# Kernel tuning notes

Measured on AMD Instinct MI355X. Metric: run time of the kernel, lower is better.

Reference implementation:

```python
"""Hybrid interleaved decoder trunk (2 layers) with adaLN conditioning.

Layer i uses token mixer (i mod 2):
  mixer 0: short gated convolution (LFM2 / Hymba style), Mamba-widened with a SiLU gate path
           y = W_out( silu(z) * B * conv3( C * xin ) ),  [B, C, xin, z] = W_in h
  mixer 1: chunked causal spatial-gating MLP (gMLP style), Mamba-widened with a SiLU gate path
           [u, v] = gelu(W_in h), v <- LayerNorm(v), s = u * (tril(W_s) v + b_s) per 128-chunk per group
           y = W_out( silu(z) * s )
Each sub-layer: shift, scale, gate = Linear(silu(c));  h = RMSNorm(x)*(1+scale)+shift;  x += gate * mixer(h).
Final RMSNorm.

Inputs:  x (BATCH, SEQ, D_MODEL) f32, c (BATCH, D_MODEL) f32, plus parameters.
Output:  (BATCH, SEQ, D_MODEL).
"""
import jax, jax.numpy as jnp
from jax import lax

D_MODEL = 1024
BATCH = 4
SEQ = 8192
DEPTH = 2

N_MIXERS = 2
EXPAND = 2
D_INNER = EXPAND * D_MODEL
CONV_WIDTH = 3
CHUNK = 128
GMLP_GROUPS = 8
GROUP_WIDTH = D_INNER // GMLP_GROUPS
N_CONV_LAYERS = (DEPTH + 1) // 2
N_GMLP_LAYERS = DEPTH // 2
RMS_EPS = 1e-6
LN_EPS = 1e-5


def rms_norm(x, g):
    xf = x.astype(jnp.float32)
    y = xf * lax.rsqrt(jnp.mean(xf * xf, axis=-1, keepdims=True) + RMS_EPS)
    return (y * g.astype(jnp.float32)).astype(x.dtype)


def layer_norm(x, g, b):
    xf = x.astype(jnp.float32)
    mu = jnp.mean(xf, axis=-1, keepdims=True)
    var = jnp.mean(jnp.square(xf - mu), axis=-1, keepdims=True)
    y = (xf - mu) * lax.rsqrt(var + LN_EPS)
    return (y * g.astype(jnp.float32) + b.astype(jnp.float32)).astype(x.dtype)


def short_conv_mixer(h, w_in, conv_w, conv_b, w_out):
    seq = h.shape[1]
    proj = h @ w_in
    b_gate, c_gate, xin, z = jnp.split(proj, 4, axis=-1)
    cx = c_gate * xin
    padded = jnp.pad(cx, ((0, 0), (CONV_WIDTH - 1, 0), (0, 0)))
    conv = conv_b + conv_w[CONV_WIDTH - 1] * cx
    for k in range(CONV_WIDTH - 1):
        conv = conv + conv_w[k] * padded[:, k:k + seq]
    y = jax.nn.silu(z) * b_gate * conv
    return y @ w_out


def chunked_gmlp_mixer(h, w_in, ln_g, ln_b, w_s, b_s, w_out):
    bsz, seq, _ = h.shape
    proj = h @ w_in
    uv, z = proj[..., :2 * D_INNER], proj[..., 2 * D_INNER:]
    u, v = jnp.split(jax.nn.gelu(uv, approximate=False), 2, axis=-1)
    v = layer_norm(v, ln_g, ln_b)
    n_chunks = seq // CHUNK
    v = v.reshape(bsz, n_chunks, CHUNK, GMLP_GROUPS, GROUP_WIDTH)
    causal = jnp.tril(jnp.ones((CHUNK, CHUNK), dtype=bool))
    w = jnp.where(causal[None], w_s, jnp.zeros_like(w_s)).astype(v.dtype)
    mixed = jnp.einsum('gts,bnsgc->bntgc', w, v)
    mixed = mixed + jnp.transpose(b_s)[None, None, :, :, None].astype(v.dtype)
    s = u * mixed.reshape(bsz, seq, D_INNER)
    y = jax.nn.silu(z) * s
    return y @ w_out


def setup_inputs(seed: int = 0) -> dict:
    key = jax.random.key(seed)
    ks = jax.random.split(key, 20)
    nrm = jax.random.normal
    d, e = D_MODEL, D_INNER
    return {
        "x": nrm(ks[0], (BATCH, SEQ, d), jnp.float32),
        "c": nrm(ks[1], (BATCH, d), jnp.float32),
        "mod_w": nrm(ks[2], (DEPTH, d, 3 * d), jnp.float32) * (0.5 * d ** -0.5),
        "mod_b": nrm(ks[3], (DEPTH, 3 * d), jnp.float32) * 0.02,
        "norm_g": 1.0 + 0.05 * nrm(ks[4], (DEPTH, d), jnp.float32),
        "a_w_in": nrm(ks[5], (N_CONV_LAYERS, d, 4 * e), jnp.float32) * d ** -0.5,
        "a_conv_w": nrm(ks[6], (N_CONV_LAYERS, CONV_WIDTH, e), jnp.float32) * CONV_WIDTH ** -0.5,
        "a_conv_b": nrm(ks[7], (N_CONV_LAYERS, e), jnp.float32) * 0.02,
        "a_w_out": nrm(ks[8], (N_CONV_LAYERS, e, d), jnp.float32) * e ** -0.5,
        "b_w_in": nrm(ks[9], (N_GMLP_LAYERS, d, 3 * e), jnp.float32) * d ** -0.5,
        "b_ln_g": 1.0 + 0.05 * nrm(ks[10], (N_GMLP_LAYERS, e), jnp.float32),
        "b_ln_b": 0.02 * nrm(ks[11], (N_GMLP_LAYERS, e), jnp.float32),
        "b_w_s": nrm(ks[12], (N_GMLP_LAYERS, GMLP_GROUPS, CHUNK, CHUNK), jnp.float32) * CHUNK ** -0.5,
        "b_b_s": 1.0 + 0.1 * nrm(ks[13], (N_GMLP_LAYERS, GMLP_GROUPS, CHUNK), jnp.float32),
        "b_w_out": nrm(ks[14], (N_GMLP_LAYERS, e, d), jnp.float32) * e ** -0.5,
        "final_g": 1.0 + 0.05 * nrm(ks[15], (d,), jnp.float32),
    }


def reference(x, c, mod_w, mod_b, norm_g, a_w_in, a_conv_w, a_conv_b, a_w_out,
              b_w_in, b_ln_g, b_ln_b, b_w_s, b_b_s, b_w_out, final_g):
    c_act = jax.nn.silu(c)
    for i in range(DEPTH):
        mod = c_act @ mod_w[i] + mod_b[i]
        shift, scale, gate = jnp.split(mod[:, None, :], 3, axis=-1)
        h = rms_norm(x, norm_g[i]) * (1.0 + scale) + shift
        j = i // N_MIXERS
        if i % N_MIXERS == 0:
            branch = short_conv_mixer(h, a_w_in[j], a_conv_w[j], a_conv_b[j], a_w_out[j])
        else:
            branch = chunked_gmlp_mixer(h, b_w_in[j], b_ln_g[j], b_ln_b[j],
                                        b_w_s[j], b_b_s[j], b_w_out[j])
        x = x + gate * branch
    return rms_norm(x, final_g)
```

## Files before the change

kernel.hip:

```cpp
#include <hip/hip_runtime.h>
#include <hip/hip_cooperative_groups.h>
#include <cstdio>
#include <cstdint>
namespace cg = cooperative_groups;

#define LAS __attribute__((address_space(3)))
typedef unsigned short bf16_t;
typedef short bf16x8 __attribute__((ext_vector_type(8)));
typedef float f32x4 __attribute__((ext_vector_type(4)));
typedef float f32x2 __attribute__((ext_vector_type(2)));
typedef unsigned u32x4 __attribute__((ext_vector_type(4)));
typedef unsigned u32x2 __attribute__((ext_vector_type(2)));

constexpr int DM = 1024, NB = 4, SEQ = 8192, DE = 2048, MT = NB * SEQ;
constexpr float RMS_EPS = 1e-6f, LN_EPS = 1e-5f;
constexpr int YP = DE + 64;

constexpr size_t MiB = 1u << 20;
constexpr size_t WS_CTL = 0, CTL_ZERO_BYTES = 256 * 1024;
constexpr size_t WS_MOD = 128 * 1024;
constexpr size_t WS_PART = 46 * MiB;
constexpr size_t WS_XS = 2 * MiB;
constexpr size_t WS_HG = 3 * MiB, WS_GG = 5 * MiB, WS_PC = 7 * MiB;
constexpr size_t WS_WS = 9 * MiB;
constexpr size_t WS_W1 = 10 * MiB;
constexpr size_t WS_W2 = 26 * MiB;
constexpr size_t WS_W3 = 30 * MiB;
constexpr size_t WS_W4 = 42 * MiB;
constexpr size_t WS_H = 48 * MiB;
constexpr size_t WS_Y = 112 * MiB;
constexpr size_t WS_VT = 248 * MiB;
constexpr size_t WS_X1 = 376 * MiB;
constexpr size_t WS_END = 440 * MiB;

constexpr int STAGE_BYTES = 131072, EPI_OFF = 131072, LDS_BYTES = 147456;

constexpr int BM = 256, BK = 64, HALF = 128, HTB = HALF * BK * 2, NXCD = 8, WGM = 8;
__host__ __device__ __forceinline__ int lds_byte(int r, int c) { const int st = (r >> 4) * 2 + (c >> 5), rr = r & 15, cc = c & 31, ob = rr * 64 + cc * 2; return st * 1024 + (ob ^ (((ob >> 9) & 1) << 5)); }
__host__ __device__ __forceinline__ void stage_rc(int b, int& R, int& C) { const int st = b / 1024, sb = b % 1024, swz = sb ^ (((sb >> 9) & 1) << 5); R = (st >> 1) * 16 + swz / 64; C = (st & 1) * 32 + (swz % 64) / 2; }
__host__ __device__ __forceinline__ int perm32(int rho) { const int n = rho >> 4, i = rho & 15; return 8 * (i >> 2) + 4 * n + (i & 3); }

struct Unit { int pm, pn; };
struct GemmDesc { const bf16_t* A; const bf16_t* Bt; int K; size_t tstepA, hstepA, tstepB, hstepB; int nM, nN; int ldA, ldB; };

struct StaticOrder {
    int nM, nN, nwg, G, c;
    __device__ void init(int nM_, int nN_, int G_, int c_) { nM = nM_; nN = nN_; nwg = nM * nN; G = G_; c = c_; }
    __device__ bool next(int i, Unit& u) const {
        const long L = (long)i * G + c; if (L >= nwg) return false;
        int wgid = (int)L; { const int q = nwg / NXCD, r = nwg % NXCD, xcd = wgid % NXCD, off = wgid / NXCD; wgid = (xcd < r ? xcd * (q + 1) : r * (q + 1) + (xcd - r) * q) + off; }
        const int nig = WGM * nN, gid = wgid / nig, fm = gid * WGM, gsz = (nM - fm) < WGM ? (nM - fm) : WGM;
        u.pm = fm + ((wgid % nig) % gsz); u.pn = (wgid % nig) / gsz; return true;
    }
};

__device__ __forceinline__ unsigned cvt_pk_bf16(float lo, float hi) { unsigned r; asm volatile("v_cvt_pk_bf16_f32 %0, %1, %2" : "=v"(r) : "v"(lo), "v"(hi)); return r; }
__device__ __forceinline__ f32x2 gelu_pk(f32x2 v) {
    const f32x2 av = __builtin_elementwise_abs(v), d = av * 0.2316418882f + 1.0f;
    f32x2 t; t.x = __builtin_amdgcn_rcpf(d.x); t.y = __builtin_amdgcn_rcpf(d.y);
    f32x2 q = t * 0.5307027145f + (-0.7265760135f); q = q * t + 0.7107068705f; q = q * t + (-0.142248368f); q = q * t + 0.127414796f; q = q * t;
    const f32x2 s = (v * v) * (-0.72134752044f);
    f32x2 e; e.x = __builtin_amdgcn_exp2f(s.x); e.y = __builtin_amdgcn_exp2f(s.y);
    const f32x2 c = 0.5f - q * e;
    return av * c + v * 0.5f;
}
__device__ __forceinline__ f32x4 gelu4(f32x4 v) { const f32x2 a = gelu_pk((f32x2){v[0], v[1]}), b = gelu_pk((f32x2){v[2], v[3]}); return (f32x4){a.x, a.y, b.x, b.y}; }
__device__ __forceinline__ float silu1(float z) { return z * __builtin_amdgcn_rcpf(1.0f + __builtin_amdgcn_exp2f(-1.4426950408889634f * z)); }
__device__ __forceinline__ f32x2 silu2(f32x2 z) {
    const f32x2 a = z * (-1.4426950408889634f);
    f32x2 e; e.x = __builtin_amdgcn_exp2f(a.x); e.y = __builtin_amdgcn_exp2f(a.y);
    const f32x2 d = e + 1.0f;
    f32x2 r; r.x = __builtin_amdgcn_rcpf(d.x); r.y = __builtin_amdgcn_rcpf(d.y);
    return z * r;
}
__device__ __forceinline__ f32x4 silu4(f32x4 z) { const f32x2 a = silu2((f32x2){z[0], z[1]}), b = silu2((f32x2){z[2], z[3]}); return (f32x4){a.x, a.y, b.x, b.y}; }
#define EPI_BARRIER() do { asm volatile("s_waitcnt lgkmcnt(0)" ::: "memory"); __builtin_amdgcn_s_barrier(); asm volatile("" ::: "memory"); } while (0)


struct EpiConv {
    static __host__ __device__ __forceinline__ int brow(int R) { return ((R >> 4) & 1) * 2048 + (R >> 5) * 16 + (R & 15); }
    bf16_t* Y; const float* cw; const float* cb; float* HG; float* GG; float* PC;
    __device__ __forceinline__ void operator()(f32x4 (&acc)[2][2][4][2], const Unit& u, int wr, int wc, int fr, int fq, LAS unsigned char* lds, int tid) const {
        LAS float* halo = (LAS float*)(lds + EPI_OFF);
        const int jl = 16 * wc + 4 * fq, j = 64 * u.pn + jl;
#pragma unroll
        for (int ai = 0; ai < 2; ++ai)
#pragma unroll
            for (int m = 0; m < 4; ++m) {
                const f32x4 Bg = acc[ai][0][m][0], Cg = acc[ai][0][m][1], Xi = acc[ai][1][m][0], Z = acc[ai][1][m][1];
                const f32x4 cx = Cg * Xi, g = silu4(Z) * Bg;
                acc[ai][0][m][1] = cx; acc[ai][1][m][1] = g;
                const int G = ai * 8 + wr * 4 + m;
                if (fr >= 14) {
                    *(LAS f32x4*)(halo + (G * 2 + (fr - 14)) * 64 + jl) = cx;
                    if (G == 15) *(f32x4*)(HG + ((size_t)(u.pm * 2 + (fr - 14))) * 2048 + j) = cx;
                }
            }
        EPI_BARRIER();
        const f32x4 w0 = *(const f32x4*)(cw + j), w1 = *(const f32x4*)(cw + 2048 + j), w2 = *(const f32x4*)(cw + 4096 + j), cbv = *(const f32x4*)(cb + j);
#pragma unroll
        for (int ai = 0; ai < 2; ++ai)
#pragma unroll
            for (int m = 0; m < 4; ++m) {
                const int G = ai * 8 + wr * 4 + m;
                const f32x4 cx = acc[ai][0][m][1], g = acc[ai][1][m][1];
                f32x4 h1 = (f32x4){0.f, 0.f, 0.f, 0.f}, hB = h1;
                if (G > 0) { h1 = *(const LAS f32x4*)(halo + ((G - 1) * 2 + 1) * 64 + jl); hB = *(const LAS f32x4*)(halo + ((G - 1) * 2 + (fr < 1 ? 0 : 1)) * 64 + jl); }
                f32x4 p1, p2;
#pragma unroll
                for (int e = 0; e < 4; ++e) { p1[e] = __shfl_up(cx[e], 1, 16); p2[e] = __shfl_up(cx[e], 2, 16); }
                if (fr < 1) p1 = h1;
                if (fr < 2) p2 = hB;
                const f32x4 pc = cbv + w2 * cx + w1 * p1 + w0 * p2, yv = g * pc;
                const size_t row = (size_t)u.pm * 256 + 16 * G + fr;
                u32x2 w; w.x = cvt_pk_bf16(yv[0], yv[1]); w.y = cvt_pk_bf16(yv[2], yv[3]);
                *(u32x2*)(Y + row * YP + j) = w;
                if (G == 0 && fr < 2) { *(f32x4*)(GG + ((size_t)(u.pm * 2 + fr)) * 2048 + j) = g; *(f32x4*)(PC + ((size_t)(u.pm * 2 + fr)) * 2048 + j) = pc; }
            }
    }
};

struct EpiRes {
    static __host__ __device__ __forceinline__ int brow(int R) { return R; }
    const float* xin; float* out; const float* gate;
    __device__ __forceinline__ void operator()(f32x4 (&acc)[2][2][4][2], const Unit& u, int wr, int wc, int fr, int fq, LAS unsigned char* lds, int tid) const {
        const int row0 = u.pm * BM + wr * 64 + fr, col0 = u.pn * BM + wc * 32 + 4 * fq;
        const float* gp = gate + (size_t)(u.pm >> 5) * 3072 + col0;
        f32x4 gv[2][2];
#pragma unroll
        for (int bj = 0; bj < 2; ++bj)
#pragma unroll
            for (int n = 0; n < 2; ++n) gv[bj][n] = *(const f32x4*)(gp + bj * HALF + n * 16);
#pragma unroll
        for (int ai = 0; ai < 2; ++ai)
#pragma unroll
            for (int m = 0; m < 4; ++m) { const size_t off = (size_t)(row0 + ai * HALF + m * 16) * DM + col0;
#pragma unroll
                for (int bj = 0; bj < 2; ++bj)
#pragma unroll
                    for (int n = 0; n < 2; ++n) { const f32x4 xv = *(const f32x4*)(xin + off + bj * HALF + n * 16); *(f32x4*)(out + off + bj * HALF + n * 16) = xv + gv[bj][n] * acc[ai][bj][m][n]; }
                if (m & 1) asm volatile("" ::: "memory"); }
    }
};

template <int MODE> struct EpiResNorm {
    static __host__ __device__ __forceinline__ int brow(int R) { return (R & ~31) + perm32(R & 31); }
    const float* xin; float* out; bf16_t* Hn; const float* gate; const float* gam; const float* modl; float* XS; unsigned* cnt; bf16_t* X1;
    __device__ __forceinline__ void operator()(f32x4 (&acc)[2][2][4][2], const Unit& u_, int wr_, int wc_, int fr_, int fq_, LAS unsigned char* lds, int tid_) const {
        Unit u; u.pm = u_.pm; u.pn = u_.pn; asm volatile("" : "+s"(u.pm), "+s"(u.pn));
        int tid = tid_; asm volatile("" : "+v"(tid));
        const int wid = __builtin_amdgcn_readfirstlane(tid >> 6), wr = wid >> 2, wc = wid & 3, fr = tid & 15, fq = (tid >> 4) & 3;
        LAS float* P = (LAS float*)(lds + EPI_OFF);
        LAS float* S = (LAS float*)(lds + EPI_OFF + 4096);
        const int b = u.pm >> 5;
        const int row0 = u.pm * BM + wr * 64 + fr, col0 = u.pn * BM + wc * 32 + 8 * fq;
        {
            f32x4 gv[2][2];
#pragma unroll
            for (int bj = 0; bj < 2; ++bj)
#pragma unroll
                for (int n = 0; n < 2; ++n) gv[bj][n] = *(const f32x4*)(gate + (size_t)b * 3072 + col0 + bj * HALF + 4 * n);
            if (MODE == 0) {
#pragma unroll
            for (int ai = 0; ai < 2; ++ai) {
                f32x4 xt[4][2][2];
#pragma unroll
                for (int m = 0; m < 4; ++m) { const unsigned off = (unsigned)(row0 + ai * HALF + m * 16) * DM + col0;
#pragma unroll
                    for (int bj = 0; bj < 2; ++bj)
// ... 61 lines not shown
            unsigned sp = 0;
            while ((unsigned)__builtin_amdgcn_readfirstlane(__hip_atomic_load(cnt + 64 * u.pm, __ATOMIC_RELAXED, __HIP_MEMORY_SCOPE_AGENT)) < 16u) { __builtin_amdgcn_s_sleep(1); if (++sp > (1u << 20)) break; }
            __builtin_amdgcn_fence(__ATOMIC_ACQUIRE, "agent");
            asm volatile("s_waitcnt vmcnt(0)" ::: "memory");
        }
        EPI_BARRIER();
        if (wid < 4) { float t = 0.f;
#pragma unroll
            for (int p = 0; p < 4; ++p) t += __hip_atomic_load(XS + ((size_t)(u.pm * 4 + p)) * 256 + tid, __ATOMIC_RELAXED, __HIP_MEMORY_SCOPE_AGENT);
            S[tid] = 1.0f / sqrtf(t * (1.0f / DM) + RMS_EPS); }
        EPI_BARRIER();
#pragma unroll
        for (int bj = 0; bj < 2; ++bj) {
            f32x4 mul[2], sh[2];
#pragma unroll
            for (int n = 0; n < 2; ++n) { const int c = col0 + bj * HALF + 4 * n; const f32x4 gg = *(const f32x4*)(gam + c);
                if (MODE == 0) { const f32x4 sc = *(const f32x4*)(modl + (size_t)b * 3072 + 1024 + c); mul[n] = gg * (sc + 1.0f); sh[n] = *(const f32x4*)(modl + (size_t)b * 3072 + c); }
                else { mul[n] = gg; sh[n] = (f32x4){0.f, 0.f, 0.f, 0.f}; } }
#pragma unroll
            for (int ai = 0; ai < 2; ++ai)
#pragma unroll
                for (int m = 0; m < 4; ++m) { const int r = ai * HALF + wr * 64 + m * 16 + fr; const float rs = S[r]; const unsigned off = (unsigned)(u.pm * BM + r) * DM + col0 + bj * HALF;
                    const f32x4 o0 = acc[ai][bj][m][0] * rs * mul[0] + sh[0], o1 = acc[ai][bj][m][1] * rs * mul[1] + sh[1];
                    if (MODE == 0) { u32x4 w; w.x = cvt_pk_bf16(o0[0], o0[1]); w.y = cvt_pk_bf16(o0[2], o0[3]); w.z = cvt_pk_bf16(o1[0], o1[1]); w.w = cvt_pk_bf16(o1[2], o1[3]); *(u32x4*)(Hn + off) = w; }
                    else { *(f32x4*)(out + off) = o0; *(f32x4*)(out + off + 4) = o1; } }
            asm volatile("" ::: "memory");
        }
    }
};

__device__ __forceinline__ float row16_sum(float x) {
    x += __builtin_bit_cast(float, __builtin_amdgcn_update_dpp(0, __builtin_bit_cast(int, x), 0x128, 0xf, 0xf, true));
    x += __builtin_bit_cast(float, __builtin_amdgcn_update_dpp(0, __builtin_bit_cast(int, x), 0x124, 0xf, 0xf, true));
    x += __builtin_bit_cast(float, __builtin_amdgcn_update_dpp(0, __builtin_bit_cast(int, x), 0x122, 0xf, 0xf, true));
    x += __builtin_bit_cast(float, __builtin_amdgcn_update_dpp(0, __builtin_bit_cast(int, x), 0x121, 0xf, 0xf, true));
    return x;
}
struct EpiV {
    static __host__ __device__ __forceinline__ int brow(int R) { return (R & ~31) + perm32(R & 31); }
    bf16_t* VT; f32x2* PART;
    __device__ __forceinline__ void operator()(f32x4 (&acc)[2][2][4][2], const Unit& u, int wr, int wc, int fr, int fq, LAS unsigned char* lds, int tid) const {
        LAS float* red = (LAS float*)(lds + EPI_OFF);
#pragma unroll
        for (int bj = 0; bj < 2; ++bj) {
            const int chunk = 2 * u.pn + bj;
            f32x4 s0 = (f32x4){0.f, 0.f, 0.f, 0.f}, s1 = s0, q0 = s0, q1 = s0;
#pragma unroll
            for (int ai = 0; ai < 2; ++ai)
#pragma unroll
                for (int m = 0; m < 4; ++m) {
                    const int f = 256 * u.pm + 128 * ai + 64 * wr + 16 * m + fr;
                    const f32x4 v0 = gelu4(acc[ai][bj][m][0]), v1 = gelu4(acc[ai][bj][m][1]);
                    s0 += v0; s1 += v1; q0 += v0 * v0; q1 += v1 * v1;
                    u32x4 w; w.x = cvt_pk_bf16(v0[0], v0[1]); w.y = cvt_pk_bf16(v0[2], v0[3]); w.z = cvt_pk_bf16(v1[0], v1[1]); w.w = cvt_pk_bf16(v1[2], v1[3]);
                    *(u32x4*)(VT + ((size_t)chunk * 2048 + f) * 128 + 32 * wc + 8 * fq) = w;
                }
#pragma unroll
            for (int e = 0; e < 4; ++e) { s0[e] = row16_sum(s0[e]); s1[e] = row16_sum(s1[e]); q0[e] = row16_sum(q0[e]); q1[e] = row16_sum(q1[e]); }
            if (fr == 0) {
                LAS f32x4* rp = (LAS f32x4*)(red + ((size_t)((wr * 2 + bj) * 128) + 32 * wc + 8 * fq) * 2);
                rp[0] = (f32x4){s0[0], q0[0], s0[1], q0[1]}; rp[1] = (f32x4){s0[2], q0[2], s0[3], q0[3]};
                rp[2] = (f32x4){s1[0], q1[0], s1[1], q1[1]}; rp[3] = (f32x4){s1[2], q1[2], s1[3], q1[3]};
            }
        }
        EPI_BARRIER();
        if (tid < 256) { const LAS f32x2* r2 = (const LAS f32x2*)red; const int bj = tid >> 7, t = tid & 127;
            const f32x2 a = r2[(0 * 2 + bj) * 128 + t], b = r2[(1 * 2 + bj) * 128 + t];
            PART[(size_t)u.pm * MT + 256 * u.pn + tid] = a + b; }
    }
};

struct EpiMix {
    static __host__ __device__ __forceinline__ int brow(int R) { return (R & ~31) + perm32(R & 31); }
    bf16_t* Y; const bf16_t* VT; const bf16_t* WS; const f32x2* stats; const float* lng; const float* lnb; const float* bs;
    __device__ __forceinline__ void operator()(f32x4 (&acc)[2][2][4][2], const Unit& u_, int wr_, int wc_, int fr_, int fq_, LAS unsigned char* lds, int tid_) const {
        Unit u; u.pm = u_.pm; u.pn = u_.pn; asm volatile("" : "+s"(u.pm), "+s"(u.pn));
        int tid = tid_; asm volatile("" : "+v"(tid));
        const int wid = __builtin_amdgcn_readfirstlane(tid >> 6), wr = wid >> 2, wc = wid & 3, fr = tid & 15, fq = (tid >> 4) & 3;
        LAS float* TSA = (LAS float*)(lds + EPI_OFF);
        LAS float* TSB = (LAS float*)(lds + EPI_OFF + 1024);
        const int grp = u.pn >> 1, j0 = 128 * u.pn;
        const int jx = j0 + 32 * wc + 8 * (fr >> 2) + (fr & 3);
        const bf16_t* vbase = VT + ((size_t)(2 * u.pm) * 2048 + jx) * 128 + 8 * fq;
        u32x4 raw[2][4];
#pragma unroll
        for (int n = 0; n < 2; ++n)
#pragma unroll
            for (int k = 0; k < 4; ++k) raw[n][k] = *(const u32x4*)(vbase + n * 512 + 32 * k);
        if (tid < 256) { const unsigned tok = 256u * u.pm + tid; f32x2 sq = stats[tok];
#pragma unroll
            for (int p = 1; p < 8; ++p) sq += stats[(size_t)p * MT + tok];
            const float mean = sq.x * (1.0f / 2048.0f); float var = sq.y * (1.0f / 2048.0f) - mean * mean; var = var < 0.f ? 0.f : var;
            const float rstd = 1.0f / sqrtf(var + LN_EPS); TSA[tid] = rstd; TSB[tid] = -mean * rstd; }
        float lg[2], lb[2];
#pragma unroll
        for (int n = 0; n < 2; ++n) { lg[n] = lng[jx + 4 * n]; lb[n] = lnb[jx + 4 * n]; }
// ... 19 lines not shown
                        o[h] = cvt_pk_bf16(v.x, v.y); }
                    Xf[n][k] = __builtin_bit_cast(bf16x8, o);
                }
            if (ai == 0) {
#pragma unroll
                for (int n = 0; n < 2; ++n)
#pragma unroll
                    for (int k = 0; k < 4; ++k) raw[n][k] = *(const u32x4*)(vbase + (size_t)2048 * 128 + n * 512 + 32 * k);
            }
#pragma unroll
            for (int m = 0; m < 4; ++m) {
                const int t = 64 * wr + 16 * m + fr;
                const bf16_t* wp = WS + ((size_t)grp * 128 + t) * 128 + 8 * fq;
                bf16x8 Yf[4];
#pragma unroll
                for (int k = 0; k < 4; ++k) Yf[k] = *(const bf16x8*)(wp + 32 * k);
                const float bst = bs[grp * 128 + t];
                f32x4 mx0 = (f32x4){0.f, 0.f, 0.f, 0.f}, mx1 = mx0;
#pragma unroll
                for (int k = 0; k < 4; ++k) { mx0 = __builtin_amdgcn_mfma_f32_16x16x32_bf16(Xf[0][k], Yf[k], mx0, 0, 0, 0); mx1 = __builtin_amdgcn_mfma_f32_16x16x32_bf16(Xf[1][k], Yf[k], mx1, 0, 0, 0); }
                const f32x4 y0 = silu4(acc[ai][1][m][0]) * (gelu4(acc[ai][0][m][0]) * (mx0 + bst));
                const f32x4 y1 = silu4(acc[ai][1][m][1]) * (gelu4(acc[ai][0][m][1]) * (mx1 + bst));
                u32x4 w; w.x = cvt_pk_bf16(y0[0], y0[1]); w.y = cvt_pk_bf16(y0[2], y0[3]); w.z = cvt_pk_bf16(y1[0], y1[1]); w.w = cvt_pk_bf16(y1[2], y1[3]);
                *(u32x4*)(Y + ((size_t)256 * u.pm + 128 * ai + t) * YP + j0 + 32 * wc + 8 * fq) = w;
            }
        }
    }
};

__device__ __forceinline__ f32x4 zero4() {
    f32x2 lo, hi;
    asm volatile("v_mov_b64 %0, 0" : "=v"(lo)); asm volatile("v_mov_b64 %0, 0" : "=v"(hi));
    return (f32x4){lo.x, lo.y, hi.x, hi.y};
}
template <class Epi>
__device__ __forceinline__ void gemm_phase(LAS unsigned char* lds, const GemmDesc g, const StaticOrder& S, const Epi& E) {
    const int tid = threadIdx.x, wid = __builtin_amdgcn_readfirstlane(tid >> 6), lane = tid & 63, wr = wid >> 2, wc = wid & 3, fr = lane & 15, fq = lane >> 4;
    const int K = g.K, nt = K / BK;
    unsigned voffA[2], voffB[2];
#pragma unroll
    for (int i = 0; i < 2; ++i) { int R, C; stage_rc(tid * 16 + i * 8192, R, C); voffA[i] = (unsigned)(R * g.ldA + C) * 2u; voffB[i] = (unsigned)(Epi::brow(R) * g.ldB + C) * 2u; }
    const size_t kstep = (size_t)(BK * 2);
    const size_t hstepA = g.hstepA, hstepB = g.hstepB;
    const unsigned ldsw = (unsigned)wid * 1024u;
    const int aoff = lds_byte(wr * 64 + fr, fq * 8), boff = lds_byte(wc * 32 + fr, fq * 8);
#define PG8_SA(b, h) (((b) * 2 + (h)) * HTB)
#define PG8_SB(b, h) ((4 + (b) * 2 + (h)) * HTB)
#define PG8_STAGE(bufoff, gbase, voff) do { _Pragma("unroll") for (int _i = 0; _i < 2; ++_i) \
        __builtin_amdgcn_global_load_lds((const unsigned*)((const char*)(gbase) + (voff)[_i]), (LAS unsigned*)(lds + (bufoff) + ldsw + _i * 8192), 16, 0, 0); } while (0)
#define PG8_LDA(dst, b, h) do { _Pragma("unroll") for (int m = 0; m < 4; ++m) _Pragma("unroll") for (int k = 0; k < 2; ++k) dst[m][k] = *(const LAS bf16x8*)(lds + PG8_SA(b, h) + aoff + m * 2048 + k * 1024); } while (0)
#define PG8_LDB(dst, b, h) do { _Pragma("unroll") for (int n = 0; n < 2; ++n) _Pragma("unroll") for (int k = 0; k < 2; ++k) dst[n][k] = *(const LAS bf16x8*)(lds + PG8_SB(b, h) + boff + n * 2048 + k * 1024); } while (0)
#define PG8_MMA(ai, bj, At, Bt) do { __builtin_amdgcn_s_setprio(1); _Pragma("unroll") for (int m = 0; m < 4; ++m) _Pragma("unroll") for (int n = 0; n < 2; ++n) _Pragma("unroll") for (int k = 0; k < 2; ++k) \
        acc[ai][bj][m][n] = __builtin_amdgcn_mfma_f32_16x16x32_bf16(Bt[n][k], At[m][k], acc[ai][bj][m][n], 0, 0, 0); __builtin_amdgcn_s_setprio(0); } while (0)
#define PG8_WAIT_V(n) asm volatile("s_waitcnt vmcnt(" #n ")" ::: "memory")
#define PG8_WAIT_L(n) asm volatile("s_waitcnt lgkmcnt(" #n ")" ::: "memory")
#define PG8_BAR __builtin_amdgcn_s_barrier()
#define PG8_SCHED __builtin_amdgcn_sched_barrier(0)
    Unit cur, nxt; int ui = 0;
    if (!S.next(0, cur)) return;
    f32x4 acc[2][2][4][2];
#pragma unroll
    for (int a = 0; a < 2; ++a)
#pragma unroll
        for (int b = 0; b < 2; ++b)
#pragma unroll
            for (int m = 0; m < 4; ++m)
#pragma unroll
                for (int n = 0; n < 2; ++n) acc[a][b][m][n] = zero4();
    bf16x8 At[4][2], B0[2][2], B1[2][2];
    const char* cA = (const char*)g.A + (size_t)cur.pm * g.tstepA; const char* cB = (const char*)g.Bt + (size_t)cur.pn * g.tstepB;
    PG8_STAGE(PG8_SB(0, 0), cB, voffB); PG8_STAGE(PG8_SB(0, 1), cB + hstepB, voffB); PG8_STAGE(PG8_SA(0, 0), cA, voffA); PG8_STAGE(PG8_SA(0, 1), cA + hstepA, voffA);
    if (wr == 1) PG8_BAR;
    PG8_WAIT_V(2); PG8_BAR;
    PG8_STAGE(PG8_SB(1, 0), cB + kstep, voffB); PG8_STAGE(PG8_SA(1, 0), cA + kstep, voffA); PG8_STAGE(PG8_SB(1, 1), cB + hstepB + kstep, voffB);
    PG8_WAIT_V(6); PG8_BAR;
    for (;;) {
        const bool has_next = S.next(ui + 1, nxt);
        const char* nA = has_next ? (const char*)g.A + (size_t)nxt.pm * g.tstepA : cA; const char* nB = has_next ? (const char*)g.Bt + (size_t)nxt.pn * g.tstepB : cB;
        for (int t = 0; t < nt; t += 2) {
            const bool last = (t == nt - 2);
            const char* a1 = cA + (size_t)(t + 1) * kstep;
            const char* a2 = last ? nA : cA + (size_t)(t + 2) * kstep; const char* b2 = last ? nB : cB + (size_t)(t + 2) * kstep;
            const char* a3 = a2 + kstep; const char* b3 = b2 + kstep;
            PG8_LDB(B0, 0, 0); PG8_LDB(B1, 0, 1); PG8_SCHED; PG8_LDA(At, 0, 0); PG8_STAGE(PG8_SA(1, 1), a1 + hstepA, voffA);
            PG8_WAIT_V(8); PG8_WAIT_L(0); PG8_BAR; PG8_MMA(0, 0, At, B0); PG8_MMA(0, 1, At, B1); PG8_BAR; PG8_SCHED;
            PG8_LDA(At, 0, 1); PG8_STAGE(PG8_SB(0, 0), b2, voffB); PG8_STAGE(PG8_SB(0, 1), b2 + hstepB, voffB); PG8_STAGE(PG8_SA(0, 0), a2, voffA);
            PG8_WAIT_V(8); PG8_WAIT_L(0); PG8_BAR; PG8_MMA(1, 0, At, B0); PG8_MMA(1, 1, At, B1); PG8_BAR; PG8_SCHED;
            PG8_LDB(B0, 1, 0); PG8_LDB(B1, 1, 1); PG8_SCHED; PG8_LDA(At, 1, 0); PG8_STAGE(PG8_SA(0, 1), a2 + hstepA, voffA);
            PG8_WAIT_V(8); PG8_WAIT_L(0); PG8_BAR; PG8_MMA(0, 0, At, B0); PG8_MMA(0, 1, At, B1); PG8_BAR; PG8_SCHED;
            PG8_LDA(At, 1, 1); PG8_STAGE(PG8_SB(1, 0), b3, voffB); PG8_STAGE(PG8_SB(1, 1), b3 + hstepB, voffB); PG8_STAGE(PG8_SA(1, 0), a3, voffA);
            PG8_WAIT_V(8); PG8_WAIT_L(0); PG8_BAR; PG8_MMA(1, 0, At, B0); PG8_MMA(1, 1, At, B1); PG8_BAR; PG8_SCHED;
        }
        if (wr == 0) PG8_BAR;
        E(acc, cur, wr, wc, fr, fq, lds, tid);
        if (!has_next) break;
#pragma unroll
        for (int a = 0; a < 2; ++a)
#pragma unroll
            for (int b = 0; b < 2; ++b)
#pragma unroll
                for (int m = 0; m < 4; ++m)
// ... 15 lines not shown
#undef PG8_BAR
#undef PG8_SCHED
}

__device__ __forceinline__ unsigned f2bf(float f) { unsigned u = __builtin_bit_cast(unsigned, f); return (u + 0x7fffu + ((u >> 16) & 1u)) >> 16; }
__device__ __forceinline__ unsigned pk2(float lo, float hi) { return f2bf(lo) | (f2bf(hi) << 16); }
__device__ __forceinline__ float wave_sum(float v) {
#pragma unroll
    for (int o = 1; o < 64; o <<= 1) v += __shfl_xor(v, o);
    return v;
}
__device__ __forceinline__ void p0_transpose_item(const float* W, int K, int N, bf16_t* WT, LAS float* scr, int item, int lane) {
    const int nblk = N / 32, kb = item / nblk, nb = item % nblk, k0 = 64 * kb, n0 = 32 * nb;
    float tv[32];
#pragma unroll
    for (int i = 0; i < 32; ++i) { const int kk = 2 * i + (lane >> 5); tv[i] = W[(size_t)(k0 + kk) * N + n0 + (lane & 31)]; }
#pragma unroll
    for (int i = 0; i < 32; ++i) { const int kk = 2 * i + (lane >> 5); scr[kk * 33 + (lane & 31)] = tv[i]; }
    asm volatile("s_waitcnt lgkmcnt(0)" ::: "memory");
    const int c = lane & 7;
#pragma unroll
    for (int jx = 0; jx < 4; ++jx) { const int n = (lane >> 3) + 8 * jx; const LAS float* s = scr + (8 * c) * 33 + n;
        u32x4 o; o.x = pk2(s[0 * 33], s[1 * 33]); o.y = pk2(s[2 * 33], s[3 * 33]); o.z = pk2(s[4 * 33], s[5 * 33]); o.w = pk2(s[6 * 33], s[7 * 33]);
        *(u32x4*)(WT + (size_t)(n0 + n) * K + k0 + 8 * c) = o; }
    asm volatile("s_waitcnt lgkmcnt(0)" ::: "memory");
}

#define XB_TMO      128
#define XB_XCNT(j)  (256  + 64 * (j))
#define XB_XSUB(j)  (1280 + 64 * (j))
#define XB_XGEN(j)  (2304 + 64 * (j))
#define XB_TOP      3328
#define XB_TOPGEN   3392
#define XB_SPIN_CAP (1u << 18)
__device__ __forceinline__ unsigned xb_ld(unsigned* p)              { return __hip_atomic_load(p, __ATOMIC_RELAXED, __HIP_MEMORY_SCOPE_AGENT); }
__device__ __forceinline__ unsigned xb_add(unsigned* p, unsigned v) { return __hip_atomic_fetch_add(p, v, __ATOMIC_RELAXED, __HIP_MEMORY_SCOPE_AGENT); }
__device__ __forceinline__ unsigned xb_xcc_id() { return (unsigned)__builtin_amdgcn_s_getreg((3 << 11) | 20) & 0xFu; }
#define XB_SPIN(cond, bar) do { unsigned _sp = 0; while (cond) { __builtin_amdgcn_s_sleep(1); \
    if ((++_sp & 255u) == 0u) { if (xb_ld(&(bar)[XB_TMO])) break; if (_sp > XB_SPIN_CAP) { atomicAdd(&(bar)[XB_TMO], 1u); break; } } } } while (0)
struct XcdBarrier { unsigned* bar; unsigned x; volatile LAS unsigned* st; };
__device__ __forceinline__ XcdBarrier xcd_barrier_post(unsigned* bar, volatile LAS unsigned* st) {
    XcdBarrier b; b.bar = bar; b.x = xb_xcc_id(); b.st = st;
    if (threadIdx.x == 0) (void)xb_add(&bar[XB_XCNT(b.x)], 1u);
    return b;
}
__device__ __forceinline__ void xcd_barrier_complete(unsigned* bar, unsigned x, unsigned& nloc, unsigned& nx) {
    const unsigned G = gridDim.x * gridDim.y * gridDim.z;
// ... 40 lines not shown
struct Args { const float* in[16]; float* out; unsigned char* ws; int ph_lo, ph_hi; };

__device__ __forceinline__ void norm_rows_bf16(const float* X, bf16_t* H, const float* gam, const float* modl, int gw, int NGW, int lane) {
    for (int m0 = gw * 4; m0 < MT; m0 += NGW * 4) {
        const int b = m0 >> 13;
        f32x4 v[4][4]; float ss[4];
#pragma unroll
        for (int r = 0; r < 4; ++r) { const f32x4* xr = (const f32x4*)(X + (size_t)(m0 + r) * DM) + lane;
#pragma unroll
            for (int j = 0; j < 4; ++j) v[r][j] = xr[64 * j]; }
#pragma unroll
        for (int r = 0; r < 4; ++r) { float s = 0.f;
#pragma unroll
            for (int j = 0; j < 4; ++j) s += (v[r][j][0] * v[r][j][0] + v[r][j][1] * v[r][j][1]) + (v[r][j][2] * v[r][j][2] + v[r][j][3] * v[r][j][3]);
            ss[r] = 1.0f / sqrtf(wave_sum(s) * (1.0f / DM) + RMS_EPS); }
        const float* mb = modl + (size_t)b * 3072;
#pragma unroll
        for (int j = 0; j < 4; ++j) { const int col = 256 * j + 4 * lane;
            const f32x4 gg = *(const f32x4*)(gam + col), sh = *(const f32x4*)(mb + col), sc = *(const f32x4*)(mb + 1024 + col);
            const f32x4 mul = gg * (sc + 1.0f);
#pragma unroll
            for (int r = 0; r < 4; ++r) { const f32x4 o = v[r][j] * ss[r] * mul + sh;
                u32x2 w; w.x = pk2(o[0], o[1]); w.y = pk2(o[2], o[3]);
                *(u32x2*)(H + (size_t)(m0 + r) * DM + col) = w; } }
    }
}

__global__ void __launch_bounds__(512, 2) fwd_megakernel(Args args) {
    extern __shared__ __attribute__((aligned(16))) unsigned char lds_raw[];
    LAS unsigned char* lds = (LAS unsigned char*)lds_raw;
    cg::grid_group grid = cg::this_grid();
    const int tid = threadIdx.x, lane = tid & 63, wave = __builtin_amdgcn_readfirstlane(tid >> 6);
    const int G = gridDim.x, bx = blockIdx.x, gw = bx * 8 + wave, NGW = G * 8;
    unsigned char* ws = args.ws;
    const float* x = args.in[0]; const float* cvec = args.in[1]; const float* mod_w = args.in[2]; const float* mod_b = args.in[3]; const float* norm_g = args.in[4];
    const float* a_w_in = args.in[5]; const float* a_conv_w = args.in[6]; const float* a_conv_b = args.in[7]; const float* a_w_out = args.in[8];
    const float* b_w_in = args.in[9]; const float* b_ln_g = args.in[10]; const float* b_ln_b = args.in[11]; const float* b_w_s = args.in[12]; const float* b_b_s = args.in[13];
    const float* b_w_out = args.in[14]; const float* final_g = args.in[15];
    float* out = args.out;
    float* MOD = (float*)(ws + WS_MOD); f32x2* PART = (f32x2*)(ws + WS_PART);
    float* HG = (float*)(ws + WS_HG); float* GG = (float*)(ws + WS_GG); float* PC = (float*)(ws + WS_PC);
    bf16_t* WSb = (bf16_t*)(ws + WS_WS); bf16_t* W1t = (bf16_t*)(ws + WS_W1); bf16_t* W2t = (bf16_t*)(ws + WS_W2); bf16_t* W3t = (bf16_t*)(ws + WS_W3); bf16_t* W4t = (bf16_t*)(ws + WS_W4);
    bf16_t* H = (bf16_t*)(ws + WS_H); bf16_t* Y = (bf16_t*)(ws + WS_Y); bf16_t* VT = (bf16_t*)(ws + WS_VT);
    const int lo = args.ph_lo, hi = args.ph_hi;
    if (lo < 0) grid.sync();
#define IN(k) (lo <= (k) && (k) < hi)
#define SEAM(k) do { if (IN(k) && IN((k) + 1)) xcd_barrier(xbar); } while (0)
// ... 17 lines not shown
            float a0 = 0.f, a1 = 0.f, a2 = 0.f, a3 = 0.f;
#pragma unroll
            for (int kk = 0; kk < 32; ++kk) { a0 += sc[kk] * wv[kk]; a1 += sc[32 + kk] * wv[kk]; a2 += sc[64 + kk] * wv[kk]; a3 += sc[96 + kk] * wv[kk]; }
            if (ks == 0) { const float bv = mod_b[l * 3072 + n]; a0 += bv; a1 += bv; a2 += bv; a3 += bv; }
            float* mp = MOD + (size_t)l * 4 * 3072 + n;
            atomicAdd(mp, a0); atomicAdd(mp + 3072, a1); atomicAdd(mp + 2 * 3072, a2); atomicAdd(mp + 3 * 3072, a3);
        }
        __syncthreads();
        LAS float* scr = (LAS float*)(lds + wave * 16384);
        constexpr int I1 = (DM / 64) * (4 * DE / 32), I2 = (DE / 64) * (DM / 32), I3 = (DM / 64) * (3 * DE / 32), I4 = I2;
        for (int it = gw; it < I1 + I2 + I3 + I4; it += NGW) {
            int r = it;
            if (r < I1) { p0_transpose_item(a_w_in, DM, 4 * DE, W1t, scr, r, lane); continue; } r -= I1;
            if (r < I2) { p0_transpose_item(a_w_out, DE, DM, W2t, scr, r, lane); continue; } r -= I2;
            if (r < I3) { p0_transpose_item(b_w_in, DM, 3 * DE, W3t, scr, r, lane); continue; } r -= I3;
            p0_transpose_item(b_w_out, DE, DM, W4t, scr, r, lane);
        }
        for (int i = bx * 512 + tid; i < 8 * 128 * 128; i += G * 512) { const int s = i & 127, t = (i >> 7) & 127; WSb[i] = (bf16_t)f2bf(s <= t ? b_w_s[i] : 0.0f); }
    }
    SEAM(0);
    if (IN(1)) norm_rows_bf16(x, H, norm_g, MOD, gw, NGW, lane);
    SEAM(1);
    if (IN(2)) {
        GemmDesc g{H, W1t, DM, (size_t)256 * DM * 2, (size_t)128 * DM * 2, (size_t)64 * DM * 2, (size_t)4096 * DM * 2, MT / 256, 32, DM, DM};
        StaticOrder S; S.init(g.nM, g.nN, G, bx);
        EpiConv E{Y, a_conv_w, a_conv_b, HG, GG, PC};
        gemm_phase<EpiConv>(lds, g, S, E);
    }
    if (IN(2) && IN(4)) xcd_barrier(xbar);
    if (IN(4)) {
        GemmDesc g{Y, W2t, DE, (size_t)256 * YP * 2, (size_t)128 * YP * 2, (size_t)256 * DE * 2, (size_t)128 * DE * 2, MT / 256, 4, YP, DE};
        StaticOrder S; S.init(g.nM, g.nN, G, bx);
        { Unit fu;
          for (int ui = 0; S.next(ui, fu); ++ui) {
            const int pm = fu.pm; if ((pm & 31) == 0) continue;
            for (int it = tid; it < 1024; it += 512) {
                const int i = it >> 9, j = (it & 511) * 4;
                const f32x4 g = *(const f32x4*)(GG + ((size_t)(pm * 2 + i)) * 2048 + j), pc = *(const f32x4*)(PC + ((size_t)(pm * 2 + i)) * 2048 + j);
                const f32x4 c15 = *(const f32x4*)(HG + ((size_t)((pm - 1) * 2 + 1)) * 2048 + j), c14 = *(const f32x4*)(HG + ((size_t)((pm - 1) * 2 + 0)) * 2048 + j);
                const f32x4 w0 = *(const f32x4*)(a_conv_w + j), w1 = *(const f32x4*)(a_conv_w + 2048 + j);
                const f32x4 add = (i == 0) ? (w1 * c15 + w0 * c14) : (w0 * c15);
                const f32x4 yv = g * (pc + add);
                u32x2 w; w.x = pk2(yv[0], yv[1]); w.y = pk2(yv[2], yv[3]);
                *(u32x2*)(Y + ((size_t)pm * 256 + i) * YP + j) = w;
            }
          }
          asm volatile("s_waitcnt vmcnt(0)" ::: "memory"); __syncthreads(); }
        EpiResNorm<0> E{x, out, H, MOD + 2048, norm_g + DM, MOD + 4 * 3072, (float*)(ws + WS_XS), (unsigned*)(ws + WS_CTL) + 8192, (bf16_t*)(ws + WS_X1)};
        gemm_phase<EpiResNorm<0>>(lds, g, S, E);
    }
    if (IN(4) && IN(6)) xcd_barrier(xbar);
    if (IN(6)) {
        GemmDesc g{W3t + (size_t)2048 * DM, H, DM, (size_t)256 * DM * 2, (size_t)128 * DM * 2, (size_t)256 * DM * 2, (size_t)128 * DM * 2, 8, MT / 256, DM, DM};
        StaticOrder S; S.init(g.nM, g.nN, G, bx);
        EpiV E{VT, PART};
        gemm_phase<EpiV>(lds, g, S, E);
    }
    SEAM(6);
    if (IN(7)) {
        GemmDesc g{H, W3t, DM, (size_t)256 * DM * 2, (size_t)128 * DM * 2, (size_t)128 * DM * 2, (size_t)4096 * DM * 2, MT / 256, 16, DM, DM};
        StaticOrder S; S.init(g.nM, g.nN, G, bx);
        EpiMix E{Y, VT, WSb, PART, b_ln_g, b_ln_b, b_b_s};
        gemm_phase<EpiMix>(lds, g, S, E);
    }
    SEAM(7);
    if (IN(8)) {
        GemmDesc g{Y, W4t, DE, (size_t)256 * YP * 2, (size_t)128 * YP * 2, (size_t)256 * DE * 2, (size_t)128 * DE * 2, MT / 256, 4, YP, DE};
        StaticOrder S; S.init(g.nM, g.nN, G, bx);
        EpiResNorm<1> E{out, out, nullptr, MOD + 4 * 3072 + 2048, final_g, nullptr, (float*)(ws + WS_XS) + 128 * 4 * 256, (unsigned*)(ws + WS_CTL) + 8192 + 128 * 64, (bf16_t*)(ws + WS_X1)};
        gemm_phase<EpiResNorm<1>>(lds, g, S, E);
    }
#undef IN
#undef SEAM
}

#ifndef MK_MULTI
#define MK_MULTI 0
#endif
extern "C" void kernel_launch(void* const* d_in, const int* in_sizes, int n_in, void* d_out, int out_size, void* d_ws, size_t ws_size, hipStream_t stream) {
    static int grid = 0;
    if (grid == 0) {
        if (n_in != 16 || out_size != MT * DM || ws_size < WS_END) { fprintf(stderr, "kernel_launch: unexpected shapes (n_in %d out %d ws %zu)\n", n_in, out_size, ws_size); grid = -1; return; }
        int dev = 0, cus = 0, per_cu = 0;
        hipGetDevice(&dev); hipDeviceGetAttribute(&cus, hipDeviceAttributeMultiprocessorCount, dev);
        if (hipFuncSetAttribute((const void*)fwd_megakernel, hipFuncAttributeMaxDynamicSharedMemorySize, LDS_BYTES) != hipSuccess) { fprintf(stderr, "kernel_launch: hipFuncSetAttribute failed\n"); grid = -1; return; }
        if (hipOccupancyMaxActiveBlocksPerMultiprocessor(&per_cu, (const void*)fwd_megakernel, 512, LDS_BYTES) != hipSuccess || per_cu < 1) { fprintf(stderr, "kernel_launch: occupancy query says %d\n", per_cu); per_cu = 1; }
        (void)hipGetLastError();
        grid = cus * per_cu;
    }
    if (grid < 0) return;
// ... 14 lines not shown
```

Measured before the change: 1.256 ms.

## Store GEMM operands in pre-swizzled LDS-tile layout in global memory

```diff
diff --git a/kernel.hip b/kernel.hip
--- a/kernel.hip
+++ b/kernel.hip
@@ -14,7 +14,7 @@
 
 constexpr int DM = 1024, NB = 4, SEQ = 8192, DE = 2048, MT = NB * SEQ;
 constexpr float RMS_EPS = 1e-6f, LN_EPS = 1e-5f;
-constexpr int YP = DE + 64;
+constexpr int YP = DE;
 
 constexpr size_t MiB = 1u << 20;
 constexpr size_t WS_CTL = 0, CTL_ZERO_BYTES = 256 * 1024;
@@ -40,8 +40,9 @@
 __host__ __device__ __forceinline__ void stage_rc(int b, int& R, int& C) { const int st = b / 1024, sb = b % 1024, swz = sb ^ (((sb >> 9) & 1) << 5); R = (st >> 1) * 16 + swz / 64; C = (st & 1) * 32 + (swz % 64) / 2; }
 __host__ __device__ __forceinline__ int perm32(int rho) { const int n = rho >> 4, i = rho & 15; return 8 * (i >> 2) + 4 * n + (i & 3); }
 
+__host__ __device__ __forceinline__ size_t tiled_elem(int row, int col, int nKt) { return (size_t)((row >> 7) * nKt + (col >> 6)) * 8192 + (size_t)(lds_byte(row & 127, col & 63) >> 1); }
 struct Unit { int pm, pn; };
-struct GemmDesc { const bf16_t* A; const bf16_t* Bt; int K; size_t tstepA, hstepA, tstepB, hstepB; int nM, nN; int ldA, ldB; };
+struct GemmDesc { const bf16_t* A; const bf16_t* Bt; int K; size_t tstepA, hstepA, tstepB, hstepB; int nM, nN; int pnHalf; };
 
 struct StaticOrder {
     int nM, nN, nwg, G, c;
@@ -78,7 +79,7 @@
 
 
 struct EpiConv {
-    static __host__ __device__ __forceinline__ int brow(int R) { return ((R >> 4) & 1) * 2048 + (R >> 5) * 16 + (R & 15); }
+    static __host__ __device__ __forceinline__ unsigned boff(int R, int C, int nKt) { return (unsigned)(((R >> 4) & 1) * 16 * nKt) * 16384u + (unsigned)(R >> 5) * 2048u + (unsigned)lds_byte(R & 15, C); }
     bf16_t* Y; const float* cw; const float* cb; float* HG; float* GG; float* PC;
     __device__ __forceinline__ void operator()(f32x4 (&acc)[2][2][4][2], const Unit& u, int wr, int wc, int fr, int fq, LAS unsigned char* lds, int tid) const {
         LAS float* halo = (LAS float*)(lds + EPI_OFF);
@@ -114,14 +115,14 @@
                 const f32x4 pc = cbv + w2 * cx + w1 * p1 + w0 * p2, yv = g * pc;
                 const size_t row = (size_t)u.pm * 256 + 16 * G + fr;
                 u32x2 w; w.x = cvt_pk_bf16(yv[0], yv[1]); w.y = cvt_pk_bf16(yv[2], yv[3]);
-                *(u32x2*)(Y + row * YP + j) = w;
+                *(u32x2*)(Y + tiled_elem((int)row, j, DE / 64)) = w;
                 if (G == 0 && fr < 2) { *(f32x4*)(GG + ((size_t)(u.pm * 2 + fr)) * 2048 + j) = g; *(f32x4*)(PC + ((size_t)(u.pm * 2 + fr)) * 2048 + j) = pc; }
             }
     }
 };
 
 struct EpiRes {
-    static __host__ __device__ __forceinline__ int brow(int R) { return R; }
+    static __host__ __device__ __forceinline__ unsigned boff(int R, int C, int nKt) { return (unsigned)lds_byte(R, C); }
     const float* xin; float* out; const float* gate;
     __device__ __forceinline__ void operator()(f32x4 (&acc)[2][2][4][2], const Unit& u, int wr, int wc, int fr, int fq, LAS unsigned char* lds, int tid) const {
         const int row0 = u.pm * BM + wr * 64 + fr, col0 = u.pn * BM + wc * 32 + 4 * fq;
@@ -144,7 +145,7 @@
 };
 
 template <int MODE> struct EpiResNorm {
-    static __host__ __device__ __forceinline__ int brow(int R) { return (R & ~31) + perm32(R & 31); }
+    static __host__ __device__ __forceinline__ unsigned boff(int R, int C, int nKt) { return (unsigned)lds_byte((R & ~31) + perm32(R & 31), C); }
     const float* xin; float* out; bf16_t* Hn; const float* gate; const float* gam; const float* modl; float* XS; unsigned* cnt; bf16_t* X1;
     __device__ __forceinline__ void operator()(f32x4 (&acc)[2][2][4][2], const Unit& u_, int wr_, int wc_, int fr_, int fq_, LAS unsigned char* lds, int tid_) const {
         Unit u; u.pm = u_.pm; u.pn = u_.pn; asm volatile("" : "+s"(u.pm), "+s"(u.pn));
@@ -252,7 +253,7 @@
 #pragma unroll
                 for (int m = 0; m < 4; ++m) { const int r = ai * HALF + wr * 64 + m * 16 + fr; const float rs = S[r]; const unsigned off = (unsigned)(u.pm * BM + r) * DM + col0 + bj * HALF;
                     const f32x4 o0 = acc[ai][bj][m][0] * rs * mul[0] + sh[0], o1 = acc[ai][bj][m][1] * rs * mul[1] + sh[1];
-                    if (MODE == 0) { u32x4 w; w.x = cvt_pk_bf16(o0[0], o0[1]); w.y = cvt_pk_bf16(o0[2], o0[3]); w.z = cvt_pk_bf16(o1[0], o1[1]); w.w = cvt_pk_bf16(o1[2], o1[3]); *(u32x4*)(Hn + off) = w; }
+                    if (MODE == 0) { u32x4 w; w.x = cvt_pk_bf16(o0[0], o0[1]); w.y = cvt_pk_bf16(o0[2], o0[3]); w.z = cvt_pk_bf16(o1[0], o1[1]); w.w = cvt_pk_bf16(o1[2], o1[3]); *(u32x4*)(Hn + tiled_elem(u.pm * BM + r, col0 + bj * HALF, DM / 64)) = w; }
                     else { *(f32x4*)(out + off) = o0; *(f32x4*)(out + off + 4) = o1; } }
             asm volatile("" ::: "memory");
         }
@@ -267,7 +268,7 @@
     return x;
 }
 struct EpiV {
-    static __host__ __device__ __forceinline__ int brow(int R) { return (R & ~31) + perm32(R & 31); }
+    static __host__ __device__ __forceinline__ unsigned boff(int R, int C, int nKt) { return (unsigned)lds_byte((R & ~31) + perm32(R & 31), C); }
     bf16_t* VT; f32x2* PART;
     __device__ __forceinline__ void operator()(f32x4 (&acc)[2][2][4][2], const Unit& u, int wr, int wc, int fr, int fq, LAS unsigned char* lds, int tid) const {
         LAS float* red = (LAS float*)(lds + EPI_OFF);
@@ -301,7 +302,7 @@
 };
 
 struct EpiMix {
-    static __host__ __device__ __forceinline__ int brow(int R) { return (R & ~31) + perm32(R & 31); }
+    static __host__ __device__ __forceinline__ unsigned boff(int R, int C, int nKt) { return (unsigned)lds_byte((R & ~31) + perm32(R & 31), C); }
     bf16_t* Y; const bf16_t* VT; const bf16_t* WS; const f32x2* stats; const float* lng; const float* lnb; const float* bs;
     __device__ __forceinline__ void operator()(f32x4 (&acc)[2][2][4][2], const Unit& u_, int wr_, int wc_, int fr_, int fq_, LAS unsigned char* lds, int tid_) const {
         Unit u; u.pm = u_.pm; u.pn = u_.pn; asm volatile("" : "+s"(u.pm), "+s"(u.pn));
@@ -367,7 +368,7 @@
                 const f32x4 y0 = silu4(acc[ai][1][m][0]) * (gelu4(acc[ai][0][m][0]) * (mx0 + bst));
                 const f32x4 y1 = silu4(acc[ai][1][m][1]) * (gelu4(acc[ai][0][m][1]) * (mx1 + bst));
                 u32x4 w; w.x = cvt_pk_bf16(y0[0], y0[1]); w.y = cvt_pk_bf16(y0[2], y0[3]); w.z = cvt_pk_bf16(y1[0], y1[1]); w.w = cvt_pk_bf16(y1[2], y1[3]);
-                *(u32x4*)(Y + ((size_t)256 * u.pm + 128 * ai + t) * YP + j0 + 32 * wc + 8 * fq) = w;
+                *(u32x4*)(Y + tiled_elem(256 * u.pm + 128 * ai + t, j0 + 32 * wc + 8 * fq, DE / 64)) = w;
             }
         }
     }
@@ -384,8 +385,8 @@
     const int K = g.K, nt = K / BK;
     unsigned voffA[2], voffB[2];
 #pragma unroll
-    for (int i = 0; i < 2; ++i) { int R, C; stage_rc(tid * 16 + i * 8192, R, C); voffA[i] = (unsigned)(R * g.ldA + C) * 2u; voffB[i] = (unsigned)(Epi::brow(R) * g.ldB + C) * 2u; }
-    const size_t kstep = (size_t)(BK * 2);
+    for (int i = 0; i < 2; ++i) { int R, C; stage_rc(tid * 16 + i * 8192, R, C); voffA[i] = (unsigned)(tid * 16 + i * 8192); voffB[i] = Epi::boff(R, C, nt); }
+    const size_t kstep = (size_t)16384;
     const size_t hstepA = g.hstepA, hstepB = g.hstepB;
     const unsigned ldsw = (unsigned)wid * 1024u;
     const int aoff = lds_byte(wr * 64 + fr, fq * 8), boff = lds_byte(wc * 32 + fr, fq * 8);
@@ -413,7 +414,7 @@
 #pragma unroll
                 for (int n = 0; n < 2; ++n) acc[a][b][m][n] = zero4();
     bf16x8 At[4][2], B0[2][2], B1[2][2];
-    const char* cA = (const char*)g.A + (size_t)cur.pm * g.tstepA; const char* cB = (const char*)g.Bt + (size_t)cur.pn * g.tstepB;
+    const char* cA = (const char*)g.A + (size_t)cur.pm * g.tstepA; const char* cB = (const char*)g.Bt + (g.pnHalf ? (size_t)(cur.pn >> 1) * g.tstepB + (size_t)(cur.pn & 1) * 8192 : (size_t)cur.pn * g.tstepB);
     PG8_STAGE(PG8_SB(0, 0), cB, voffB); PG8_STAGE(PG8_SB(0, 1), cB + hstepB, voffB); PG8_STAGE(PG8_SA(0, 0), cA, voffA); PG8_STAGE(PG8_SA(0, 1), cA + hstepA, voffA);
     if (wr == 1) PG8_BAR;
     PG8_WAIT_V(2); PG8_BAR;
@@ -421,7 +422,7 @@
     PG8_WAIT_V(6); PG8_BAR;
     for (;;) {
         const bool has_next = S.next(ui + 1, nxt);
-        const char* nA = has_next ? (const char*)g.A + (size_t)nxt.pm * g.tstepA : cA; const char* nB = has_next ? (const char*)g.Bt + (size_t)nxt.pn * g.tstepB : cB;
+        const char* nA = has_next ? (const char*)g.A + (size_t)nxt.pm * g.tstepA : cA; const char* nB = has_next ? (const char*)g.Bt + (g.pnHalf ? (size_t)(nxt.pn >> 1) * g.tstepB + (size_t)(nxt.pn & 1) * 8192 : (size_t)nxt.pn * g.tstepB) : cB;
         for (int t = 0; t < nt; t += 2) {
             const bool last = (t == nt - 2);
             const char* a1 = cA + (size_t)(t + 1) * kstep;
@@ -483,7 +484,7 @@
 #pragma unroll
     for (int jx = 0; jx < 4; ++jx) { const int n = (lane >> 3) + 8 * jx; const LAS float* s = scr + (8 * c) * 33 + n;
         u32x4 o; o.x = pk2(s[0 * 33], s[1 * 33]); o.y = pk2(s[2 * 33], s[3 * 33]); o.z = pk2(s[4 * 33], s[5 * 33]); o.w = pk2(s[6 * 33], s[7 * 33]);
-        *(u32x4*)(WT + (size_t)(n0 + n) * K + k0 + 8 * c) = o; }
+        *(u32x4*)(WT + tiled_elem(n0 + n, k0 + 8 * c, K / 64)) = o; }
     asm volatile("s_waitcnt lgkmcnt(0)" ::: "memory");
 }
 
@@ -570,7 +571,7 @@
 #pragma unroll
             for (int r = 0; r < 4; ++r) { const f32x4 o = v[r][j] * ss[r] * mul + sh;
                 u32x2 w; w.x = pk2(o[0], o[1]); w.y = pk2(o[2], o[3]);
-                *(u32x2*)(H + (size_t)(m0 + r) * DM + col) = w; } }
+                *(u32x2*)(H + tiled_elem(m0 + r, col, DM / 64)) = w; } }
     }
 }
 
@@ -634,14 +635,14 @@
     if (IN(1)) norm_rows_bf16(x, H, norm_g, MOD, gw, NGW, lane);
     SEAM(1);
     if (IN(2)) {
-        GemmDesc g{H, W1t, DM, (size_t)256 * DM * 2, (size_t)128 * DM * 2, (size_t)64 * DM * 2, (size_t)4096 * DM * 2, MT / 256, 32, DM, DM};
+        GemmDesc g{H, W1t, DM, (size_t)256 * DM * 2, (size_t)128 * DM * 2, (size_t)128 * DM * 2, (size_t)4096 * DM * 2, MT / 256, 32, 1};
         StaticOrder S; S.init(g.nM, g.nN, G, bx);
         EpiConv E{Y, a_conv_w, a_conv_b, HG, GG, PC};
         gemm_phase<EpiConv>(lds, g, S, E);
     }
     if (IN(2) && IN(4)) xcd_barrier(xbar);
     if (IN(4)) {
-        GemmDesc g{Y, W2t, DE, (size_t)256 * YP * 2, (size_t)128 * YP * 2, (size_t)256 * DE * 2, (size_t)128 * DE * 2, MT / 256, 4, YP, DE};
+        GemmDesc g{Y, W2t, DE, (size_t)256 * DE * 2, (size_t)128 * DE * 2, (size_t)256 * DE * 2, (size_t)128 * DE * 2, MT / 256, 4, 0};
         StaticOrder S; S.init(g.nM, g.nN, G, bx);
         { Unit fu;
           for (int ui = 0; S.next(ui, fu); ++ui) {
@@ -654,7 +655,7 @@
                 const f32x4 add = (i == 0) ? (w1 * c15 + w0 * c14) : (w0 * c15);
                 const f32x4 yv = g * (pc + add);
                 u32x2 w; w.x = pk2(yv[0], yv[1]); w.y = pk2(yv[2], yv[3]);
-                *(u32x2*)(Y + ((size_t)pm * 256 + i) * YP + j) = w;
+                *(u32x2*)(Y + tiled_elem(pm * 256 + i, j, DE / 64)) = w;
             }
           }
           asm volatile("s_waitcnt vmcnt(0)" ::: "memory"); __syncthreads(); }
@@ -663,21 +664,21 @@
     }
     if (IN(4) && IN(6)) xcd_barrier(xbar);
     if (IN(6)) {
-        GemmDesc g{W3t + (size_t)2048 * DM, H, DM, (size_t)256 * DM * 2, (size_t)128 * DM * 2, (size_t)256 * DM * 2, (size_t)128 * DM * 2, 8, MT / 256, DM, DM};
+        GemmDesc g{W3t + (size_t)2048 * DM, H, DM, (size_t)256 * DM * 2, (size_t)128 * DM * 2, (size_t)256 * DM * 2, (size_t)128 * DM * 2, 8, MT / 256, 0};
         StaticOrder S; S.init(g.nM, g.nN, G, bx);
         EpiV E{VT, PART};
         gemm_phase<EpiV>(lds, g, S, E);
     }
     SEAM(6);
     if (IN(7)) {
-        GemmDesc g{H, W3t, DM, (size_t)256 * DM * 2, (size_t)128 * DM * 2, (size_t)128 * DM * 2, (size_t)4096 * DM * 2, MT / 256, 16, DM, DM};
+        GemmDesc g{H, W3t, DM, (size_t)256 * DM * 2, (size_t)128 * DM * 2, (size_t)128 * DM * 2, (size_t)4096 * DM * 2, MT / 256, 16, 0};
         StaticOrder S; S.init(g.nM, g.nN, G, bx);
         EpiMix E{Y, VT, WSb, PART, b_ln_g, b_ln_b, b_b_s};
         gemm_phase<EpiMix>(lds, g, S, E);
     }
     SEAM(7);
     if (IN(8)) {
-        GemmDesc g{Y, W4t, DE, (size_t)256 * YP * 2, (size_t)128 * YP * 2, (size_t)256 * DE * 2, (size_t)128 * DE * 2, MT / 256, 4, YP, DE};
+        GemmDesc g{Y, W4t, DE, (size_t)256 * DE * 2, (size_t)128 * DE * 2, (size_t)256 * DE * 2, (size_t)128 * DE * 2, MT / 256, 4, 0};
         StaticOrder S; S.init(g.nM, g.nN, G, bx);
         EpiResNorm<1> E{out, out, nullptr, MOD + 4 * 3072 + 2048, final_g, nullptr, (float*)(ws + WS_XS) + 128 * 4 * 256, (unsigned*)(ws + WS_CTL) + 8192 + 128 * 64, (bf16_t*)(ws + WS_X1)};
         gemm_phase<EpiResNorm<1>>(lds, g, S, E);
```

New measurement: 1.243 ms. No clear change (-1.1%).
